# Optimization experiments

Measured on AMD Instinct MI355X. Metric: run time of the kernel, lower is better.

Reference implementation:

```python
"""Hybrid decoder layer with parallel head groups (Hymba-style), DEPTH layers.

Per layer:
  h = RMSNorm_pre(x)
  one combined input projection h @ W_in, columns partitioned among head groups:
    group A (chunked gMLP spatial gating, 4 channel groups x 128): u, v
    group B (sliding-window GQA with sinks + T5 relative bias, 4 q heads / 2 kv heads x 64): q, k, v
    group C (cross-attention into 256 memory tokens, 4 heads x 64): q
    SiLU gate path z of the full mixing width (Mamba-style widening)
  y = concat(A, B, C) * silu(z);  x = x + RMSNorm_post(y @ W_out)
Inputs: x (BATCH, SEQ, D_MODEL), mem (BATCH, MEM_LEN, D_MODEL) plus per-layer weights
stacked on a leading DEPTH axis and one relative-bias table shared by all layers.
Output: (BATCH, SEQ, D_MODEL).
"""
import jax, jax.numpy as jnp
from jax import lax
import numpy as np

D_MODEL = 1024
BATCH = 16
SEQ = 2048
DEPTH = 1

MEM_LEN = 256
HEAD_DIM = 64
CHUNK = 128
A_GROUPS = 4
A_WIDTH = D_MODEL // 2
A_GROUP_W = A_WIDTH // A_GROUPS
SWA_HEADS = 4
SWA_KV_HEADS = 2
SWA_WIDTH = SWA_HEADS * HEAD_DIM
SWA_KV_WIDTH = SWA_KV_HEADS * HEAD_DIM
WINDOW = 128
MEM_HEADS = 4
MEM_WIDTH = MEM_HEADS * HEAD_DIM
MIX_WIDTH = A_WIDTH + SWA_WIDTH + MEM_WIDTH
IN_WIDTH = 2 * A_WIDTH + SWA_WIDTH + 2 * SWA_KV_WIDTH + MEM_WIDTH + MIX_WIDTH
N_BUCKETS = 32
MAX_DISTANCE = 128
EPS = 1e-6
NEG = -1e30


def rms_norm(x, g):
    xf = x.astype(jnp.float32)
    y = xf * lax.rsqrt(jnp.mean(xf * xf, axis=-1, keepdims=True) + EPS)
    return (y * g.astype(jnp.float32)).astype(x.dtype)


def t5_causal_buckets(dist):
    n = np.maximum(dist, 0)
    max_exact = N_BUCKETS // 2
    large = max_exact + (np.log(np.maximum(n, 1) / max_exact) / np.log(MAX_DISTANCE / max_exact)
                         * (N_BUCKETS - max_exact)).astype(np.int32)
    large = np.minimum(large, N_BUCKETS - 1)
    return np.where(n < max_exact, n, large).astype(np.int32)


def chunked_spatial_gating(u, v, v_g, v_b, w_s, b_s):
    b, s, _ = u.shape
    nc = s // CHUNK
    vg = v.reshape(b, s, A_GROUPS, A_GROUP_W).astype(jnp.float32)
    mu = jnp.mean(vg, axis=-1, keepdims=True)
    var = jnp.mean(jnp.square(vg - mu), axis=-1, keepdims=True)
    vg = (vg - mu) * lax.rsqrt(var + EPS)
    vg = vg * v_g.reshape(A_GROUPS, A_GROUP_W).astype(jnp.float32) + v_b.reshape(A_GROUPS, A_GROUP_W).astype(jnp.float32)
    vc = vg.astype(v.dtype).reshape(b, nc, CHUNK, A_GROUPS, A_GROUP_W)
    causal = jnp.tril(jnp.ones((CHUNK, CHUNK), dtype=w_s.dtype))
    w = w_s * causal[None]
    sv = jnp.einsum('gts,bnsgc->bntgc', w, vc) + b_s.T[None, None, :, :, None]
    return u * sv.reshape(b, s, A_WIDTH)


def sliding_window_attention(q, k, v, sinks, rel_bias):
    b, s, hq, dh = q.shape
    nb = s // CHUNK
    g = hq // SWA_KV_HEADS
    qb = q.reshape(b, nb, CHUNK, SWA_KV_HEADS, g, dh)

    def band(t):
        tb = t.reshape(b, nb, CHUNK, SWA_KV_HEADS, dh)
        prev = jnp.pad(tb, ((0, 0), (1, 0), (0, 0), (0, 0), (0, 0)))[:, :-1]
        return jnp.concatenate([prev, tb], axis=2)

    kb, vb = band(k), band(v)
    logits = jnp.einsum('bnqhgd,bnjhd->bnhgqj', qb, kb).astype(jnp.float32) * (dh ** -0.5)

    qi = np.arange(CHUNK)[:, None]
    kj = np.arange(2 * CHUNK)[None, :]
    dist = qi + CHUNK - kj
    blk = np.arange(nb)[:, None, None]
    valid = (dist >= 0) & (dist < WINDOW) & (blk * CHUNK + kj - CHUNK >= 0)
    buckets = t5_causal_buckets(dist)
    bias = rel_bias.astype(jnp.float32)[buckets]
    bias = jnp.transpose(bias, (2, 0, 1)).reshape(SWA_KV_HEADS, g, CHUNK, 2 * CHUNK)

    logits = jnp.where(valid[None, :, None, None], logits + bias[None, None], NEG)
    sink = sinks.astype(jnp.float32).reshape(1, 1, SWA_KV_HEADS, g, 1, 1)
    m = jnp.maximum(jnp.max(logits, axis=-1, keepdims=True), sink)
    p = jnp.exp(logits - m)
    probs = p / (jnp.sum(p, axis=-1, keepdims=True) + jnp.exp(sink - m))
    out = jnp.einsum('bnhgqj,bnjhd->bnqhgd', probs.astype(v.dtype), vb)
    return out.reshape(b, s, hq * dh)


def memory_cross_attention(q, mem_k, mem_v):
    b, s, h, dh = q.shape
    logits = jnp.einsum('bshd,bmhd->bhsm', q, mem_k).astype(jnp.float32) * (dh ** -0.5)
    probs = jax.nn.softmax(logits, axis=-1)
    out = jnp.einsum('bhsm,bmhd->bshd', probs.astype(mem_v.dtype), mem_v)
    return out.reshape(b, s, h * dh)


def setup_inputs(seed: int = 0) -> dict:
    key = jax.random.key(seed)
    ks = jax.random.split(key, 16)
    f32 = jnp.float32
    x = jax.random.normal(ks[0], (BATCH, SEQ, D_MODEL), f32)
    mem = jax.random.normal(ks[1], (BATCH, MEM_LEN, D_MODEL), f32)
    pre_norm_g = 1.0 + 0.05 * jax.random.normal(ks[2], (DEPTH, D_MODEL), f32)
    post_norm_g = 1.0 + 0.05 * jax.random.normal(ks[3], (DEPTH, D_MODEL), f32)
    mem_norm_g = 1.0 + 0.05 * jax.random.normal(ks[4], (DEPTH, D_MODEL), f32)
    w_in = jax.random.normal(ks[5], (DEPTH, D_MODEL, IN_WIDTH), f32) * D_MODEL ** -0.5
    w_mem_kv = jax.random.normal(ks[6], (DEPTH, D_MODEL, 2 * MEM_WIDTH), f32) * D_MODEL ** -0.5
    v_norm_g = 1.0 + 0.05 * jax.random.normal(ks[7], (DEPTH, A_WIDTH), f32)
    v_norm_b = 0.02 * jax.random.normal(ks[8], (DEPTH, A_WIDTH), f32)
    w_spatial = jax.random.normal(ks[9], (DEPTH, A_GROUPS, CHUNK, CHUNK), f32) * CHUNK ** -0.5
    b_spatial = 1.0 + 0.1 * jax.random.normal(ks[10], (DEPTH, A_GROUPS, CHUNK), f32)
    attn_sinks = 0.5 * jax.random.normal(ks[11], (DEPTH, SWA_HEADS), f32)
    rel_bias = 0.5 * jax.random.normal(ks[12], (N_BUCKETS, SWA_HEADS), f32)
    w_out = jax.random.normal(ks[13], (DEPTH, MIX_WIDTH, D_MODEL), f32) * MIX_WIDTH ** -0.5
    return {"x": x, "mem": mem, "pre_norm_g": pre_norm_g, "post_norm_g": post_norm_g,
            "mem_norm_g": mem_norm_g, "w_in": w_in, "w_mem_kv": w_mem_kv,
            "v_norm_g": v_norm_g, "v_norm_b": v_norm_b, "w_spatial": w_spatial,
            "b_spatial": b_spatial, "attn_sinks": attn_sinks, "rel_bias": rel_bias,
            "w_out": w_out}


def reference(x, mem, pre_norm_g, post_norm_g, mem_norm_g, w_in, w_mem_kv, v_norm_g, v_norm_b,
              w_spatial, b_spatial, attn_sinks, rel_bias, w_out):
    b, s, _ = x.shape
    m_len = mem.shape[1]
    split_at = np.cumsum([A_WIDTH, A_WIDTH, SWA_WIDTH, SWA_KV_WIDTH, SWA_KV_WIDTH, MEM_WIDTH]).tolist()
    for layer in range(DEPTH):
        h = rms_norm(x, pre_norm_g[layer])
        proj = h @ w_in[layer]
        a_u, a_v, sq, sk, sv, mq, z = jnp.split(proj, split_at, axis=-1)

        y_a = chunked_spatial_gating(jax.nn.gelu(a_u), jax.nn.gelu(a_v), v_norm_g[layer],
                                     v_norm_b[layer], w_spatial[layer], b_spatial[layer])

        y_b = sliding_window_attention(sq.reshape(b, s, SWA_HEADS, HEAD_DIM),
                                       sk.reshape(b, s, SWA_KV_HEADS, HEAD_DIM),
                                       sv.reshape(b, s, SWA_KV_HEADS, HEAD_DIM),
                                       attn_sinks[layer], rel_bias)

        mkv = rms_norm(mem, mem_norm_g[layer]) @ w_mem_kv[layer]
        mk, mv = jnp.split(mkv, 2, axis=-1)
        y_c = memory_cross_attention(mq.reshape(b, s, MEM_HEADS, HEAD_DIM),
                                     mk.reshape(b, m_len, MEM_HEADS, HEAD_DIM),
                                     mv.reshape(b, m_len, MEM_HEADS, HEAD_DIM))

        y = jnp.concatenate([y_a, y_b, y_c], axis=-1) * jax.nn.silu(z)
        x = x + rms_norm(y @ w_out[layer], post_norm_g[layer])
    return x
```

## Files before the change

kernel.hip:

```cpp
#include <hip/hip_runtime.h>
#include <cstdio>
#include <cstdint>

namespace pg8 {
#define PG8_LAS __attribute__((address_space(3)))
typedef unsigned short bf16_t;
typedef short bf16x8 __attribute__((ext_vector_type(8)));
typedef float f32x4 __attribute__((ext_vector_type(4)));
typedef unsigned u32x4 __attribute__((ext_vector_type(4)));
constexpr int BM = 256, BK = 64, HALF = 128, HTB = HALF * BK * 2, STAGE_BYTES = 8 * HTB, NXCD = 8, WGM = 8;

__host__ __device__ __forceinline__ int lds_byte(int r, int c) { const int st = (r >> 4) * 2 + (c >> 5), rr = r & 15, cc = c & 31, ob = rr * 64 + cc * 2; return st * 1024 + (ob ^ (((ob >> 9) & 1) << 5)); }
__host__ __device__ __forceinline__ void stage_rc(int b, int& R, int& C) { const int st = b / 1024, sb = b % 1024, swz = sb ^ (((sb >> 9) & 1) << 5); R = (st >> 1) * 16 + swz / 64; C = (st & 1) * 32 + (swz % 64) / 2; }
__host__ __device__ __forceinline__ int perm32(int rho) { const int n = rho >> 4, i = rho & 15; return 8 * (i >> 2) + 4 * n + (i & 3); }

struct Unit { int pm, pn; };
struct Gemm { const bf16_t* A; const bf16_t* Bt; int M, N, K; };

struct StaticOrder {
    int nM, nN, nwg, G, c, wgm;
    __host__ __device__ void init(int M, int N, int G_, int c_, int wgm_ = WGM) { nM = M / BM; nN = N / BM; nwg = nM * nN; G = G_; c = c_; wgm = wgm_; }
    __host__ __device__ void map(int wgid, Unit& u) const {
        { const int q = nwg / NXCD, r = nwg % NXCD, xcd = wgid % NXCD, off = wgid / NXCD; wgid = (xcd < r ? xcd * (q + 1) : r * (q + 1) + (xcd - r) * q) + off; }
        const int nig = wgm * nN, gid = wgid / nig, fm = gid * wgm, gsz = (nM - fm) < wgm ? (nM - fm) : wgm;
// ... 197 lines not shown
typedef float f32x2 __attribute__((ext_vector_type(2)));
__device__ __forceinline__ f32x2 sigmoid_mul_pk(f32x2 x, f32x2 tneg) {
    f32x2 e; e.x = __builtin_amdgcn_exp2f(tneg.x); e.y = __builtin_amdgcn_exp2f(tneg.y);
    const f32x2 d = e + 1.0f; f32x2 r; r.x = __builtin_amdgcn_rcpf(d.x); r.y = __builtin_amdgcn_rcpf(d.y);
    return x * r;
}
__device__ __forceinline__ f32x2 gelu_tanh_pk(f32x2 x) { const f32x2 x2 = x * x; const f32x2 q = x2 * (-0.044715f * 1.5957691216057308f * LOG2E) + (-1.5957691216057308f * LOG2E); return sigmoid_mul_pk(x, x * q); }
__device__ __forceinline__ f32x2 silu_pk(f32x2 x) { return sigmoid_mul_pk(x, x * (-LOG2E)); }
__device__ __forceinline__ float wave_sum(float v) {
#pragma unroll
    for (int o = 1; o < 64; o <<= 1) v += __shfl_xor(v, o);
    return v;
}

#define XB_TMO      128
#define XB_XCNT(j)  (256  + 64 * (j))
#define XB_XSUB(j)  (1280 + 64 * (j))
#define XB_XGEN(j)  (2304 + 64 * (j))
#define XB_TOP      3328
#define XB_TOPGEN   3392
#define XCD_BAR_WORDS 3456
#define XB_SPIN_CAP (1u << 18)
__device__ __forceinline__ unsigned xb_ld(unsigned* p)              { return __hip_atomic_load(p, __ATOMIC_RELAXED, __HIP_MEMORY_SCOPE_AGENT); }
__device__ __forceinline__ unsigned xb_add(unsigned* p, unsigned v) { return __hip_atomic_fetch_add(p, v, __ATOMIC_RELAXED, __HIP_MEMORY_SCOPE_AGENT); }
__device__ __forceinline__ unsigned xb_xcc_id() { return (unsigned)__builtin_amdgcn_s_getreg((3 << 11) | 20) & 0xFu; }
#define XB_SPIN(cond, bar) do { unsigned _sp = 0; while (cond) { __builtin_amdgcn_s_sleep(1); \
    if ((++_sp & 255u) == 0u) { if (xb_ld(&(bar)[XB_TMO])) break; if (_sp > XB_SPIN_CAP) { atomicAdd(&(bar)[XB_TMO], 1u); break; } } } } while (0)
struct XcdBarrier { unsigned* bar; unsigned x; volatile LAS unsigned* st; unsigned n; };
__device__ __forceinline__ XcdBarrier xcd_barrier_post(unsigned* bar, volatile LAS unsigned* st, unsigned n) {
    XcdBarrier b; b.bar = bar; b.x = xb_xcc_id(); b.st = st; b.n = n;
    if (threadIdx.x == 0) (void)xb_add(&bar[XB_XCNT(b.x)], 1u);
    return b;
}
__device__ __forceinline__ void xcd_barrier_complete(unsigned* bar, unsigned x, unsigned G, unsigned& nloc, unsigned& nx) {
    unsigned sum, cnt, mine, sp = 0u;
    for (;;) {
        sum = 0u; cnt = 0u; mine = 0u;
#pragma unroll
        for (unsigned j = 0; j < 16; ++j) { const unsigned c = xb_ld(&bar[XB_XCNT(j)]); sum += c; cnt += (c > 0u) ? 1u : 0u; mine = (j == x) ? c : mine; }
        if (sum == G) break;
        __builtin_amdgcn_s_sleep(1);
        if ((++sp & 255u) == 0u) { if (xb_ld(&bar[XB_TMO])) break; if (sp > XB_SPIN_CAP) { atomicAdd(&bar[XB_TMO], 1u); break; } }
    }
    nloc = mine > 0u ? mine : 1u; nx = cnt > 0u ? cnt : 1u;
}
__device__ __forceinline__ void xcd_barrier(const XcdBarrier& b) {
    asm volatile("s_waitcnt vmcnt(0)" ::: "memory");
    __syncthreads();
    if (threadIdx.x == 0) {
        unsigned* bar = b.bar;
        __builtin_amdgcn_s_waitcnt(0);
        unsigned nloc = b.st[0], nx = b.st[1];
        if (nloc == 0u) { xcd_barrier_complete(bar, b.x, b.n, nloc, nx); b.st[0] = nloc; b.st[1] = nx; }
        const unsigned old = xb_add(&bar[XB_XSUB(b.x)], 1u);
        const unsigned gen = old / nloc;
        if (old + 1u == (gen + 1u) * nloc) {
            __builtin_amdgcn_fence(__ATOMIC_RELEASE, "agent");
            asm volatile("s_waitcnt vmcnt(0)" ::: "memory");
            const unsigned og = xb_add(&bar[XB_TOP], 1u);
            const unsigned tg = og / nx;
            if (og + 1u == (tg + 1u) * nx) xb_add(&bar[XB_TOPGEN], 1u);
            else XB_SPIN(xb_ld(&bar[XB_TOPGEN]) == tg, bar);
            __builtin_amdgcn_fence(__ATOMIC_ACQUIRE, "agent");
            xb_add(&bar[XB_XGEN(b.x)], 1u);
            asm volatile("s_waitcnt vmcnt(0)" ::: "memory");
        } else {
            XB_SPIN(xb_ld(&bar[XB_XGEN(b.x)]) == gen, bar);
            __builtin_amdgcn_fence(__ATOMIC_ACQUIRE, "agent");
            asm volatile("s_waitcnt vmcnt(0)" ::: "memory");
        }
    }
    __syncthreads();
}

struct Args {
    const float *x, *mem, *g_pre, *g_post, *g_mem, *w_in, *w_mkv, *vg, *vb, *wsp, *bsp, *sinks, *relb, *w_out;
    float* out; unsigned char* ws;
};

__device__ __forceinline__ void p0_transpose_item(const float* W, int K, int N, bf16_t* WT, int row_off, LAS float* scr, int item, int lane) {
    const int nblk = N / 32, kb = item / nblk, nb = item % nblk, k0 = 64 * kb, n0 = 32 * nb;
    float wv[32];
#pragma unroll
    for (int i = 0; i < 32; ++i) wv[i] = __builtin_nontemporal_load(&W[(size_t)(k0 + 2 * i + (lane >> 5)) * N + n0 + (lane & 31)]);
#pragma unroll
    for (int i = 0; i < 32; ++i) scr[(2 * i + (lane >> 5)) * 33 + (lane & 31)] = wv[i];
    LDS_WAIT(); asm volatile("" ::: "memory");
    const int c = lane & 7;
#pragma unroll
    for (int j = 0; j < 4; ++j) { const int n = (lane >> 3) + 8 * j; const LAS float* s = scr + (8 * c) * 33 + n;
        v4u o; o.x = pk2(s[0 * 33], s[1 * 33]); o.y = pk2(s[2 * 33], s[3 * 33]); o.z = pk2(s[4 * 33], s[5 * 33]); o.w = pk2(s[6 * 33], s[7 * 33]);
        *(GAS v4u*)(WT + (size_t)(row_off + n0 + n) * K + k0 + 8 * c) = o; }
    LDS_WAIT(); asm volatile("" ::: "memory");
}
template <int NB> __device__ __forceinline__ void rms_rows_to_bf16(const float* src, const float* g, bf16_t* dst, int m0, int m1, int step, int lane) {
    if (m0 >= m1) return;
    const int mlast = m0 + ((m1 - 1 - m0) / step) * step;
    const GAS f32x4* gr = (const GAS f32x4*)g + lane;
    f32x4 gg[4];
#pragma unroll
    for (int j = 0; j < 4; ++j) gg[j] = gr[64 * j];
    f32x4 v[NB][4], nx[NB][4];
#pragma unroll
    for (int i = 0; i < NB; ++i) { const int mr = m0 + i * step < mlast ? m0 + i * step : mlast; const GAS f32x4* xr = (const GAS f32x4*)(src + (size_t)mr * D_MODEL) + lane;
#pragma unroll
        for (int j = 0; j < 4; ++j) v[i][j] = __builtin_nontemporal_load(&xr[64 * j]); }
    for (int m = m0; m < m1; m += NB * step) {
#pragma unroll
        for (int i = 0; i < NB; ++i) { const int mn = m + (NB + i) * step, mr = mn < mlast ? mn : mlast; const GAS f32x4* xr = (const GAS f32x4*)(src + (size_t)mr * D_MODEL) + lane;
#pragma unroll
            for (int j = 0; j < 4; ++j) nx[i][j] = __builtin_nontemporal_load(&xr[64 * j]); }
#pragma unroll
        for (int i = 0; i < NB; ++i) {
            const int mi = m + i * step;
            float s = 0.f;
#pragma unroll
            for (int j = 0; j < 4; ++j) s += (v[i][j].x * v[i][j].x + v[i][j].y * v[i][j].y) + (v[i][j].z * v[i][j].z + v[i][j].w * v[i][j].w);
            const float r = rsqrtf(wave_sum(s) * (1.f / D_MODEL) + EPS);
            if (mi < m1) {
                GAS v2u* o8 = (GAS v2u*)(dst + (size_t)mi * D_MODEL) + lane;
#pragma unroll
                for (int j = 0; j < 4; ++j) { v2u w; w.x = pk2(v[i][j].x * r * gg[j].x, v[i][j].y * r * gg[j].y); w.y = pk2(v[i][j].z * r * gg[j].z, v[i][j].w * r * gg[j].w); o8[64 * j] = w; }
            }
        }
#pragma unroll
        for (int i = 0; i < NB; ++i)
#pragma unroll
            for (int j = 0; j < 4; ++j) v[i][j] = nx[i][j];
    }
}

struct EpiProj {
    static constexpr bool PERM = true;
    bf16_t* PROJ; bf16_t* MKV; int pm_base, mem_pm0, mem_b0;
    template <int ACT> __device__ __forceinline__ void tile(const pg8::f32x4 (&acc)[2][2][4][2], bf16_t* b0, bf16_t* b1, int pitch) const {
#pragma unroll
        for (int ai = 0; ai < 2; ++ai)
#pragma unroll
            for (int m = 0; m < 4; ++m) { const size_t ro = (size_t)(ai * 128 + m * 16) * pitch;
#pragma unroll
                for (int bj = 0; bj < 2; ++bj) { f32x2 p[4];
#pragma unroll
                    for (int e = 0; e < 2; ++e) { p[e] = (f32x2){acc[ai][bj][m][0][2 * e], acc[ai][bj][m][0][2 * e + 1]}; p[2 + e] = (f32x2){acc[ai][bj][m][1][2 * e], acc[ai][bj][m][1][2 * e + 1]}; }
#pragma unroll
                    for (int e = 0; e < 4; ++e) { if (ACT == 1) p[e] = gelu_tanh_pk(p[e]); else if (ACT == 2) p[e] = p[e] * QSCALE; else if (ACT == 3) p[e] = silu_pk(p[e]); }
                    pg8::u32x4 w; w.x = pg8::cvt_pk_bf16(p[0].x, p[0].y); w.y = pg8::cvt_pk_bf16(p[1].x, p[1].y); w.z = pg8::cvt_pk_bf16(p[2].x, p[2].y); w.w = pg8::cvt_pk_bf16(p[3].x, p[3].y);
                    __builtin_nontemporal_store(w, (pg8::u32x4*)((bj ? b1 : b0) + ro)); } }
    }
    __device__ __forceinline__ void operator()(const pg8::f32x4 (&acc)[2][2][4][2], const pg8::Unit& u, int wr, int wc, int fr, int fq) const {
        const int c128 = wc * 32 + 8 * fq, c64 = (wc & 1) * 32 + 8 * fq, k64 = wc >> 1;
        if (u.pn < 11) {
            const size_t row = (size_t)(pm_base + u.pm) * 256 + wr * 64 + fr;
            if (u.pn < 4) {
                bf16_t* base = PROJ + (u.pn < 2 ? PU_OFF : PV_OFF) + (size_t)(2 * (u.pn & 1)) * MT * 128 + row * 128 + c128;
                tile<1>(acc, base, base + MT * 128, 128);
            } else if (u.pn == 4 || u.pn == 6) {
                bf16_t* base = PROJ + (u.pn == 4 ? PQ_OFF : PMQ_OFF) + (size_t)k64 * MT * 64 + row * 64 + c64;
                tile<2>(acc, base, base + 2 * MT * 64, 64);
            } else if (u.pn == 5) {
                bf16_t* base = PROJ + PK_OFF + (size_t)k64 * MT * 64 + row * 64 + c64;
                tile<0>(acc, base, base + (PVV_OFF - PK_OFF), 64);
            } else {
                bf16_t* base = PROJ + PZ_OFF + (size_t)(4 * (u.pn - 7) + k64) * MT * 64 + row * 64 + c64;
                tile<3>(acc, base, base + 2 * MT * 64, 64);
            }
        } else {
            const int b = mem_b0 + (u.pm - mem_pm0); const size_t key = (size_t)wr * 64 + fr;
            bf16_t* base = MKV + (u.pn - 11) * MV_OFF + ((size_t)(b * 4 + k64) * MEM_LEN + key) * 64 + c64;
            tile<0>(acc, base, base + (size_t)2 * MEM_LEN * 64, 64);
        }
    }
};
struct EpiOut {
    static constexpr bool PERM = true;
    bf16_t* O; float* SSP; int pm_base;
    __device__ __forceinline__ void operator()(const pg8::f32x4 (&acc)[2][2][4][2], const pg8::Unit& u, int wr, int wc, int fr, int fq) const {
        const int row0 = (pm_base + u.pm) * 256 + wr * 64 + fr, col0 = u.pn * 256 + wc * 32 + 8 * fq;
#pragma unroll
        for (int ai = 0; ai < 2; ++ai)
#pragma unroll
            for (int m = 0; m < 4; ++m) { const int row = row0 + ai * 128 + m * 16; bf16_t* rowp = O + (size_t)row * D_MODEL + col0; float ss = 0.f;
#pragma unroll
                for (int bj = 0; bj < 2; ++bj) { const pg8::f32x4 v0 = acc[ai][bj][m][0], v1 = acc[ai][bj][m][1];
                    ss += (v0[0] * v0[0] + v0[1] * v0[1]) + (v0[2] * v0[2] + v0[3] * v0[3]) + (v1[0] * v1[0] + v1[1] * v1[1]) + (v1[2] * v1[2] + v1[3] * v1[3]);
                    pg8::u32x4 w; w.x = pg8::cvt_pk_bf16(v0[0], v0[1]); w.y = pg8::cvt_pk_bf16(v0[2], v0[3]); w.z = pg8::cvt_pk_bf16(v1[0], v1[1]); w.w = pg8::cvt_pk_bf16(v1[2], v1[3]);
                    *(pg8::u32x4*)(rowp + bj * 128) = w; }
                ss += __shfl_xor(ss, 16); ss += __shfl_xor(ss, 32);
                if (fq == 0) SSP[(size_t)row * 16 + u.pn * 4 + wc] = ss; }
    }
};

__device__ __forceinline__ int t5_bucket(int n) {
    if (n < 16) return n;
    int l = 16 + (int)(__logf((float)n * (1.f / 16.f)) * (16.f / 2.0794415416798357f));
    return l < 31 ? l : 31;
}

namespace mix {
typedef short bf16x8 __attribute__((ext_vector_type(8)));
typedef short s16x4 __attribute__((ext_vector_type(4)));
typedef float f32x16 __attribute__((ext_vector_type(16)));
typedef unsigned u32x4 __attribute__((ext_vector_type(4)));
typedef float f32x2_t __attribute__((ext_vector_type(2))); typedef __bf16 bf16x2_t __attribute__((ext_vector_type(2)));
constexpr int L1_OFF = 33280, STG_OFF = 66560, STG_WAVE = 8192, BIAS_OFF = 132096  , WSF_OFF = 136192, BSP_OFF = 138752  , VGB_OFF = 140800  ;
constexpr int SWA_VSTR = 256 * 64 + 64;
constexpr int X_KH = 16384, X_VH = 16512, X_VSTR = 128 * 64 + 64;
constexpr int G_GRP = 16640, G_CSTR = 64 * 64 + 64;

__device__ __forceinline__ int crow(int r, int hi) { return (r & 3) + 8 * (r >> 2) + 4 * hi; }
__device__ __forceinline__ s16x4 vtr(const LAS unsigned char* p) { return __builtin_bit_cast(s16x4, __builtin_amdgcn_ds_read_tr16_b64_v4i16((LAS s16x4*)p)); }
__device__ __forceinline__ unsigned cvtpk(float lo, float hi) { f32x2_t v = {lo, hi}; bf16x2_t b = __builtin_convertvector(v, bf16x2_t); return __builtin_bit_cast(unsigned, b); }
__device__ __forceinline__ u32x4 mul8(u32x4 a, u32x4 b) { u32x4 r;
#pragma unroll
    for (int e = 0; e < 4; ++e) r[e] = cvtpk(bflo(a[e]) * bflo(b[e]), bfhi(a[e]) * bfhi(b[e]));
    return r; }
__device__ __forceinline__ u32x4 mul8x3(u32x4 a, u32x4 b, u32x4 c) { u32x4 r;
#pragma unroll
    for (int e = 0; e < 4; ++e) r[e] = cvtpk(bflo(a[e]) * bflo(b[e]) * bflo(c[e]), bfhi(a[e]) * bfhi(b[e]) * bfhi(c[e]));
    return r; }

__device__ __forceinline__ f32x16 qk_block(const LAS unsigned char* Kt, int key0, const bf16x8 (&qf)[4], int r32, int hi, f32x16 s) {
    const int key = key0 + r32, sw = (key >> 1) & 7; const LAS unsigned char* kr = Kt + key * 128;
#pragma unroll
    for (int d0 = 0; d0 < 4; ++d0) { const bf16x8 kf = *(const LAS bf16x8*)(kr + (((2 * d0 + hi) ^ sw) << 4)); s = __builtin_amdgcn_mfma_f32_32x32x16_bf16(kf, qf[d0], s, 0, 0, 0); }
    return s;
}
__device__ __forceinline__ void pv_block(f32x16 (&o)[2], const f32x16& p, const LAS unsigned char* Vt, int vstr, int key0, int lane) {
    const LAS unsigned char* vb = Vt + (key0 + 4 * (lane >> 5) + ((lane >> 2) & 3)) * 64 + ((lane >> 4) & 1) * 32 + (lane & 3) * 8;
#pragma unroll
    for (int s = 0; s < 2; ++s) {
        u32x4 pw; pw[0] = cvtpk(p[8 * s + 0], p[8 * s + 1]); pw[1] = cvtpk(p[8 * s + 2], p[8 * s + 3]); pw[2] = cvtpk(p[8 * s + 4], p[8 * s + 5]); pw[3] = cvtpk(p[8 * s + 6], p[8 * s + 7]);
        const bf16x8 pa = __builtin_bit_cast(bf16x8, pw);
#pragma unroll
        for (int dblk = 0; dblk < 2; ++dblk) {
            const s16x4 lo = vtr(vb + dblk * vstr + s * 1024), hi4 = vtr(vb + dblk * vstr + s * 1024 + 512);
            const bf16x8 vf = {lo[0], lo[1], lo[2], lo[3], hi4[0], hi4[1], hi4[2], hi4[3]};
            o[dblk] = __builtin_amdgcn_mfma_f32_32x32x16_bf16(pa, vf, o[dblk], 0, 0, 0);
        }
    }
}
struct TileSrc { const bf16_t* p; long s_hi; };
__device__ __forceinline__ void load_half(u32x4 (&r)[4], const TileSrc t, int tid) {
    const bf16_t* p = t.p + (long)tid * 8;
#pragma unroll
    for (int it = 0; it < 4; ++it) r[it] = *(const u32x4*)(p + (it >> 1) * t.s_hi + (it & 1) * 4096);
}
__device__ __forceinline__ void write_k(const u32x4 (&r)[4], LAS unsigned char* L, bool zero_lo, int tid) {
    const int ch = tid & 7, kl = tid >> 3; LAS unsigned char* d = L + kl * 128 + ((ch ^ ((kl >> 1) & 7)) << 4);
    const unsigned keep = zero_lo ? 0u : 0xffffffffu;
#pragma unroll
    for (int it = 0; it < 4; ++it) { u32x4 v = r[it]; if (it < 2) { v[0] &= keep; v[1] &= keep; v[2] &= keep; v[3] &= keep; } *(LAS u32x4*)(d + it * 8192) = v; }
}
__device__ __forceinline__ void write_v_swa(const u32x4 (&r)[4], LAS unsigned char* L, bool zero_lo, int tid) {
    const int ch = tid & 7, kl = tid >> 3; LAS unsigned char* d = L + (ch >> 2) * SWA_VSTR + kl * 64 + (ch & 3) * 16;
    const unsigned keep = zero_lo ? 0u : 0xffffffffu;
#pragma unroll
    for (int it = 0; it < 4; ++it) { u32x4 v = r[it]; if (it < 2) { v[0] &= keep; v[1] &= keep; v[2] &= keep; v[3] &= keep; } *(LAS u32x4*)(d + it * 4096) = v; }
}
__device__ __forceinline__ void write_v_x(const u32x4 (&r)[4], LAS unsigned char* L, int tid) {
    const int ch = tid & 7, kl = tid >> 3; LAS unsigned char* d = L + (ch >> 2) * X_VSTR + kl * 64 + (ch & 3) * 16;
#pragma unroll
    for (int it = 0; it < 4; ++it) *(LAS u32x4*)(d + (it >> 1) * X_VH + (it & 1) * 4096) = r[it];
}
__device__ __forceinline__ float row16_sum(float v) {
    v += __shfl_xor(v, 1); v += __shfl_xor(v, 2); v += __shfl_xor(v, 4); v += __shfl_xor(v, 8);
    return v;
}
__device__ __forceinline__ void write_g(const u32x4 (&r)[4], LAS unsigned char* L, const LAS float* vgb, int gp, int tid) {
    const int ch = tid & 15;
#pragma unroll
    for (int it = 0; it < 4; ++it) { const int gl = it >> 1, srow = (it & 1) * 32 + (tid >> 4), g = 2 * gp + gl;
        float v[8];
#pragma unroll
        for (int e = 0; e < 4; ++e) { v[2 * e] = bflo(r[it][e]); v[2 * e + 1] = bfhi(r[it][e]); }
        const float mu = row16_sum(((v[0] + v[1]) + (v[2] + v[3])) + ((v[4] + v[5]) + (v[6] + v[7]))) * (1.f / 128.f); float sq = 0.f;
#pragma unroll
        for (int e = 0; e < 8; ++e) { v[e] -= mu; sq += v[e] * v[e]; }
        const float rs = rsqrtf(row16_sum(sq) * (1.f / 128.f) + EPS);
        const LAS f32x4* gq = (const LAS f32x4*)(vgb + g * 128 + ch * 8); const LAS f32x4* bq = (const LAS f32x4*)(vgb + 512 + g * 128 + ch * 8);
        const f32x4 g0 = gq[0], g1 = gq[1], b0 = bq[0], b1 = bq[1];
        u32x4 w;
        w[0] = cvtpk(v[0] * rs * g0[0] + b0[0], v[1] * rs * g0[1] + b0[1]); w[1] = cvtpk(v[2] * rs * g0[2] + b0[2], v[3] * rs * g0[3] + b0[3]);
        w[2] = cvtpk(v[4] * rs * g1[0] + b1[0], v[5] * rs * g1[1] + b1[1]); w[3] = cvtpk(v[6] * rs * g1[2] + b1[2], v[7] * rs * g1[3] + b1[3]);
        *(LAS u32x4*)(L + gl * G_GRP + (ch >> 2) * G_CSTR + srow * 64 + (ch & 3) * 16) = w; }
}
__device__ __forceinline__ void attn_out(const f32x16 (&o)[2], float rinv_q, LAS unsigned char* stg, LAS float* wsf, const u32x4 (&zv)[4], bf16_t* yrow0, int lane) {
    const int r32 = lane & 31, hi = lane >> 5;
    if (hi == 0) wsf[r32] = rinv_q;
    LDS_WAIT();
    LAS bf16_t* st = (LAS bf16_t*)stg;
#pragma unroll
    for (int r = 0; r < 16; ++r) { const int q = crow(r, hi); const float ri = wsf[q];
        st[q * 64 + r32] = (bf16_t)f2bf(o[0][r] * ri); st[q * 64 + 32 + r32] = (bf16_t)f2bf(o[1][r] * ri); }
    LDS_WAIT();
#pragma unroll
    for (int i = 0; i < 4; ++i) { const int row = i * 8 + (lane >> 3), ch = lane & 7;
        const u32x4 v = *(const LAS u32x4*)(stg + row * 128 + ch * 16);
        *(u32x4*)(yrow0 + (size_t)row * D_MODEL + ch * 8) = mul8(v, zv[i]); }
    LDS_WAIT();
}
__device__ __forceinline__ void load_z4(u32x4 (&zv)[4], const bf16_t* zrow0, int lane) {
#pragma unroll
    for (int i = 0; i < 4; ++i) zv[i] = __builtin_nontemporal_load((const u32x4*)(zrow0 + (size_t)(i * 8 + (lane >> 3)) * 64 + (lane & 7) * 8));
}
__device__ __forceinline__ void load_q4(bf16x8 (&q)[4], const bf16_t* qp) {
#pragma unroll
    for (int d0 = 0; d0 < 4; ++d0) q[d0] = *(const bf16x8*)(qp + 16 * d0);
}

__device__ __forceinline__ void mix_unit(int unit, LAS unsigned char* lds, const bf16_t* __restrict__ PROJ, const bf16_t* __restrict__ MKV, const bf16_t* __restrict__ WSP, bf16_t* __restrict__ Y, int tid, int wave) {
    const int b = unit >> 4, n = unit & 15, rb = wave & 3, wh = wave >> 2;
    const size_t row0 = (size_t)b * SEQ + (size_t)n * CHUNK;
    const size_t wrow0 = row0 + 32 * rb;
    LAS unsigned char* const L0 = lds; LAS unsigned char* const L1 = lds + L1_OFF;
    LAS unsigned char* stg = lds + STG_OFF + wave * STG_WAVE;
    LAS float* wsf = (LAS float*)(lds + WSF_OFF) + wave * 64;
    const LAS float* btab = (const LAS float*)(lds + BIAS_OFF);
    const LAS float* bstab = (const LAS float*)(lds + BSP_OFF);
    const LAS float* vgb = (const LAS float*)(lds + VGB_OFF);
    const int tid_in = tid;
    const bool first = (n == 0);
#define MIX_BAR() asm volatile("s_waitcnt lgkmcnt(0)\n\ts_barrier" ::: "memory")
#define MIX_LANES() int tid = tid_in; asm volatile("" : "+v"(tid)); const int lane = tid & 63, r32 = lane & 31, hi = lane >> 5; const size_t qoff = (wrow0 + r32) * 64 + 8 * hi;
    auto tile_src = [&](int j) -> TileSrc {
        TileSrc t; j = j > 15 ? 15 : j;
        if (j < 4) { t.p = PROJ + ((j & 1) ? PVV_OFF : PK_OFF) + (size_t)(j >> 1) * MT * 64 + ((long)row0 - 128) * 64; t.s_hi = 8192; }
        else if (j < 12) { const int x = j - 4, st = x >> 1; t.p = MKV + ((x & 1) ? MV_OFF : 0) + ((size_t)(b * 4 + 2 * (st >> 1)) * MEM_LEN + (st & 1) * 128) * 64; t.s_hi = (long)MEM_LEN * 64; }
        else { const int y = j - 12; t.p = PROJ + PV_OFF + (size_t)(2 * (y >> 1)) * MT * 128 + (row0 + (y & 1) * 64) * 128; t.s_hi = (long)MT * 128; }
        return t; };
    u32x4 R0[4], R1[4]; bf16x8 qf[4];
    { MIX_LANES();
      load_half(R0, tile_src(0), tid); load_q4(qf, PROJ + PQ_OFF + (size_t)wh * MT * 64 + qoff);
      MIX_BAR();
      write_k(R0, L0, first, tid);
      load_half(R1, tile_src(1), tid); load_half(R0, tile_src(2), tid); }

#pragma unroll 1
    for (int kvh = 0; kvh < 2; ++kvh) {
        const int h = 2 * kvh + wh, j = 2 * kvh;
        f32x16 s[5]; float rinv; u32x4 zv[4];
        { MIX_LANES(); (void)qoff;
          MIX_BAR();
          write_v_swa(R1, L1, first, tid);
          load_z4(zv, PROJ + PZ_OFF + (size_t)(8 + h) * MT * 64 + wrow0 * 64, lane);
          load_half(R1, tile_src(j + 3), tid);
#pragma unroll
          for (int t = 0; t < 5; ++t) {
              const LAS float* tb = btab + ((first && rb + t < 4) ? 4 : h) * 192 + (31 - r32 + 4 * hi);
#pragma unroll
              for (int r = 0; r < 16; ++r) s[t][r] = tb[32 * t + (r & 3) + 8 * (r >> 2)];
          }
#pragma unroll
          for (int t = 0; t < 5; ++t) s[t] = qk_block(L0, 32 * (rb + t), qf, r32, hi, s[t]);
          const float sink2 = btab[5 * 192 + h]; float m = sink2;
#pragma unroll
          for (int t = 0; t < 5; ++t)
#pragma unroll
              for (int r = 0; r < 16; ++r) m = fmaxf(m, s[t][r]);
          m = fmaxf(m, __shfl_xor(m, 32));
          float l = 0.f;
#pragma unroll
          for (int t = 0; t < 5; ++t)
#pragma unroll
              for (int r = 0; r < 16; ++r) { const float p = __builtin_amdgcn_exp2f(s[t][r] - m); s[t][r] = p; l += p; }
          l += __shfl_xor(l, 32);
          rinv = __builtin_amdgcn_rcpf(l + __builtin_amdgcn_exp2f(sink2 - m)); }
        { MIX_LANES();
          MIX_BAR();
          write_k(R0, L0, kvh == 0 && first, tid);
          load_q4(qf, PROJ + (kvh == 0 ? PQ_OFF + (size_t)(2 + wh) * MT * 64 : PMQ_OFF + (size_t)wh * MT * 64) + qoff);
          load_half(R0, tile_src(j + 4), tid);
          f32x16 o[2] = {};
#pragma unroll
          for (int t = 0; t < 5; ++t) pv_block(o, s[t], L1, SWA_VSTR, 32 * (rb + t), lane);
          attn_out(o, rinv, stg, wsf, zv, Y + wrow0 * D_MODEL + 512 + h * 64, lane); }
    }
    {
        float m = -INFINITY, l = 0.f; f32x16 o[2] = {};
#pragma unroll 1
        for (int st = 0; st < 4; ++st) {
            const int hp = st >> 1, half = st & 1, h = 2 * hp + wh, j = 4 + 2 * st;
            f32x16 s[4]; float f; u32x4 zv[4];
            { MIX_LANES(); (void)qoff;
              if (half == 0) { m = -INFINITY; l = 0.f; o[0] = (f32x16){}; o[1] = (f32x16){}; }
              MIX_BAR();
              write_v_x(R1, L1, tid);
              load_z4(zv, PROJ + PZ_OFF + (size_t)(12 + h) * MT * 64 + wrow0 * 64, lane);
              load_half(R1, tile_src(j + 3), tid);
              const LAS unsigned char* Kt = L0 + wh * X_KH;
#pragma unroll
              for (int t = 0; t < 4; ++t) s[t] = qk_block(Kt, 32 * t, qf, r32, hi, (f32x16){});
              float mloc = -INFINITY;
#pragma unroll
              for (int t = 0; t < 4; ++t)
#pragma unroll
                  for (int r = 0; r < 16; ++r) mloc = fmaxf(mloc, s[t][r]);
              mloc = fmaxf(mloc, __shfl_xor(mloc, 32));
              const float mn = fmaxf(m, mloc); f = __builtin_amdgcn_exp2f(m - mn);
              float ls = 0.f;
#pragma unroll
              for (int t = 0; t < 4; ++t)
#pragma unroll
                  for (int r = 0; r < 16; ++r) { const float p = __builtin_amdgcn_exp2f(s[t][r] - mn); s[t][r] = p; ls += p; }
              ls += __shfl_xor(ls, 32);
              l = l * f + ls; m = mn; }
            { MIX_LANES();
              MIX_BAR();
              if (st < 3) write_k(R0, L0, false, tid); else write_g(R0, L0, vgb, 0, tid);
              load_q4(qf, PROJ + PMQ_OFF + (size_t)(2 * (st < 3 ? ((st + 1) >> 1) : hp) + wh) * MT * 64 + qoff);
              load_half(R0, tile_src(j + 4), tid);
              if (half == 1) {
                  if (hi == 0) wsf[r32] = f;
                  LDS_WAIT();
#pragma unroll
                  for (int r = 0; r < 16; ++r) { const float fr = wsf[crow(r, hi)]; o[0][r] *= fr; o[1][r] *= fr; }
                  LDS_WAIT();
              }
              const LAS unsigned char* Vt = L1 + wh * X_VH;
#pragma unroll
              for (int t = 0; t < 4; ++t) pv_block(o, s[t], Vt, X_VSTR, 32 * t, lane);
              if (half == 1) attn_out(o, __builtin_amdgcn_rcpf(l), stg, wsf, zv, Y + wrow0 * D_MODEL + 768 + h * 64, lane); }
        }
    }
#pragma unroll 1
    for (int gp = 0; gp < 2; ++gp) {
        const int g = 2 * gp + wh, nks = 2 * rb + 2, j = 12 + 2 * gp;
        f32x16 acc[4] = {}; u32x4 uv[8], zv[8]; bf16x8 af[8];
        { MIX_LANES(); (void)qoff;
          const bf16_t* wrow = WSP + ((size_t)(g * 128 + 32 * rb + r32)) * 128 + 8 * hi;
#pragma unroll
          for (int ks = 0; ks < 8; ++ks) af[ks] = *(const bf16x8*)(wrow + 16 * ks);
          MIX_BAR();
          write_g(R1, L1, vgb, gp, tid);
#pragma unroll
          for (int i = 0; i < 8; ++i) { const size_t row = wrow0 + i * 4 + (lane >> 4); const int ch = lane & 15;
              uv[i] = __builtin_nontemporal_load((const u32x4*)(PROJ + PU_OFF + (size_t)g * MT * 128 + row * 128 + ch * 8));
              zv[i] = __builtin_nontemporal_load((const u32x4*)(PROJ + PZ_OFF + (size_t)(2 * g + (ch >> 3)) * MT * 64 + row * 64 + (ch & 7) * 8)); }
          load_half(R1, tile_src(j + 3), tid);
          const LAS unsigned char* tb = L0 + wh * G_GRP + (8 * hi + ((lane >> 2) & 3)) * 64 + ((lane >> 4) & 1) * 32 + (lane & 3) * 8;
#pragma unroll
          for (int ks = 0; ks < 4; ++ks) if (ks < nks) {
#pragma unroll
              for (int cb = 0; cb < 4; ++cb) {
                  const s16x4 lo = vtr(tb + cb * G_CSTR + ks * 1024), hi4 = vtr(tb + cb * G_CSTR + ks * 1024 + 256);
                  const bf16x8 bfv = {lo[0], lo[1], lo[2], lo[3], hi4[0], hi4[1], hi4[2], hi4[3]};
                  acc[cb] = __builtin_amdgcn_mfma_f32_32x32x16_bf16(af[ks], bfv, acc[cb], 0, 0, 0);
              }
          } }
        { MIX_LANES(); (void)qoff;
          MIX_BAR();
          if (gp == 0) write_g(R0, L0, vgb, 1, tid);
          load_half(R0, tile_src(j + 4), tid);
          const LAS unsigned char* tb = L1 + wh * G_GRP + (8 * hi + ((lane >> 2) & 3)) * 64 + ((lane >> 4) & 1) * 32 + (lane & 3) * 8;
#pragma unroll
          for (int ks = 4; ks < 8; ++ks) if (ks < nks) {
#pragma unroll
              for (int cb = 0; cb < 4; ++cb) {
                  const s16x4 lo = vtr(tb + cb * G_CSTR + (ks - 4) * 1024), hi4 = vtr(tb + cb * G_CSTR + (ks - 4) * 1024 + 256);
                  const bf16x8 bfv = {lo[0], lo[1], lo[2], lo[3], hi4[0], hi4[1], hi4[2], hi4[3]};
                  acc[cb] = __builtin_amdgcn_mfma_f32_32x32x16_bf16(af[ks], bfv, acc[cb], 0, 0, 0);
              }
          }
          LAS bf16_t* st = (LAS bf16_t*)stg;
#pragma unroll
          for (int r = 0; r < 16; ++r) { const int t = crow(r, hi); const float bs = bstab[g * 128 + 32 * rb + t];
#pragma unroll
              for (int cb = 0; cb < 4; ++cb) st[t * 128 + cb * 32 + r32] = (bf16_t)f2bf(acc[cb][r] + bs); }
          LDS_WAIT();
#pragma unroll
          for (int i = 0; i < 8; ++i) { const int row = i * 4 + (lane >> 4), ch = lane & 15;
              const u32x4 sv = *(const LAS u32x4*)(stg + row * 256 + ch * 16);
              *(u32x4*)(Y + (wrow0 + row) * D_MODEL + g * 128 + ch * 8) = mul8x3(sv, uv[i], zv[i]); }
          LDS_WAIT(); }
    }
    { MIX_BAR(); }
#undef MIX_LANES
#undef MIX_BAR
}
}

__global__ void __launch_bounds__(NWAVES * 64, 2) hymba_fwd(Args args) {
    extern __shared__ __attribute__((aligned(16))) unsigned char lds_raw[];
    LAS unsigned char* lds = (LAS unsigned char*)lds_raw;
    volatile LAS unsigned* MISC = (volatile LAS unsigned*)(lds + MISC_OFF);
    const int tid = threadIdx.x, lane = tid & 63, wave = __builtin_amdgcn_readfirstlane(tid >> 6);
    const int G = gridDim.x; const int bx = blockIdx.x; const int vcu = (G % 8 == 0) ? (bx % 8) * (G / 8) + bx / 8 : bx;
    unsigned char* ws = args.ws;
    unsigned* ctl = (unsigned*)(ws + WS_CTL);
    bf16_t* WIN_T = (bf16_t*)(ws + WS_WIN); bf16_t* WOUT_T = (bf16_t*)(ws + WS_WOUT); bf16_t* WSP = (bf16_t*)(ws + WS_WSP); float* SSP = (float*)(ws + WS_SSP);
    bf16_t* XN = (bf16_t*)(ws + WS_XN); bf16_t* PROJ = (bf16_t*)(ws + WS_PROJ); bf16_t* MKV = (bf16_t*)(ws + WS_MKV); bf16_t* Y = (bf16_t*)(ws + WS_Y); bf16_t* O = (bf16_t*)(ws + WS_O);
    for (int u = tid; u < (LDS_BYTES - LDSCTL_OFF) / 4; u += NWAVES * 64) ((LAS unsigned*)(lds + LDSCTL_OFF))[u] = 0u;
    __syncthreads();
    const int NG = (G == 256) ? 2 : 1, Gg = G / NG, grp = bx / Gg, cg = bx - grp * Gg;
    const int vcug = (Gg % 8 == 0) ? (cg % 8) * (Gg / 8) + cg / 8 : cg;
    const int MH = M_TOK / NG, MMH = M_MEM / NG, row_base = grp * MH, pm_base = row_base / 256;
    XcdBarrier barG = xcd_barrier_post(ctl + CW_BAR, MISC + 8, (unsigned)G);
    XcdBarrier barH = barG;
    if (NG == 2) barH = xcd_barrier_post(ctl + CW_BAR + (1 + grp) * XCD_BAR_WORDS, MISC + 10, (unsigned)Gg);
    const int gw = vcu * NWAVES + wave, NGW = G * NWAVES, gwg = vcug * NWAVES + wave, NGWg = Gg * NWAVES;

    {
        rms_rows_to_bf16<4>(args.x, args.g_pre, XN, gw, MH, NGW, lane);
        rms_rows_to_bf16<2>(args.mem, args.g_mem, XN + (size_t)M_TOK * D_MODEL, gw, M_MEM, NGW, lane);
        LAS float* scr = (LAS float*)(lds + wave * 16384);
        constexpr int I_IN = (D_MODEL / 64) * (IN_WIDTH / 32), I_MKV = (D_MODEL / 64) * (MKV_W / 32), I_OUT = (D_MODEL / 64) * (D_MODEL / 32);
        for (int it = NGW - 1 - gw; it < I_IN + I_MKV + I_OUT; it += NGW) {
            int r = it;
            if (r < I_IN) { p0_transpose_item(args.w_in, D_MODEL, IN_WIDTH, WIN_T, 0, scr, r, lane); continue; } r -= I_IN;
            if (r < I_MKV) { p0_transpose_item(args.w_mkv, D_MODEL, MKV_W, WIN_T, IN_WIDTH, scr, r, lane); continue; } r -= I_MKV;
            p0_transpose_item(args.w_out, D_MODEL, D_MODEL, WOUT_T, 0, scr, r, lane);
        }
        for (int e = bx * 512 + tid; e < 4 * 128 * 128; e += G * 512) { const int s = e & 127, t = (e >> 7) & 127; WSP[e] = (bf16_t)f2bf(s <= t ? args.wsp[e] : 0.f); }
        xcd_barrier(barG);
    }
    if (grp == 1) {
        rms_rows_to_bf16<4>(args.x + (size_t)row_base * D_MODEL, args.g_pre, XN + (size_t)row_base * D_MODEL, gwg, MH, NGWg, lane);
        xcd_barrier(barH);
    }
    {
        pg8::Gemm g{XN + (size_t)row_base * D_MODEL, WIN_T, MH, IN_WIDTH + MKV_W, D_MODEL};
        pg8::MergedOrder S; S.S.init(MH, IN_WIDTH, Gg, cg, NG == 2 ? 4 : 8); S.eM = MMH / 256; S.eN = MKV_W / 256; S.ePm0 = (M_TOK + grp * MMH - row_base) / 256;
        EpiProj E{PROJ, MKV, pm_base, S.ePm0, grp * (BATCH / NG)};
        pg8::gemm_phase<EpiProj, pg8::MergedOrder, true, true>(lds, g, S, E);
        xcd_barrier(barH);
    }
    {
        for (int idx = tid; idx < 5 * 192; idx += NWAVES * 64) { const int h = idx / 192, dist = 159 - (idx % 192);
            ((LAS float*)(lds + mix::BIAS_OFF))[idx] = (h < 4 && dist >= 0 && dist < 128) ? args.relb[t5_bucket(dist) * 4 + h] * LOG2E : -INFINITY; }
        if (tid < 4) ((LAS float*)(lds + mix::BIAS_OFF))[5 * 192 + tid] = args.sinks[tid] * LOG2E;
        ((LAS float*)(lds + mix::BSP_OFF))[tid] = args.bsp[tid];
        ((LAS float*)(lds + mix::VGB_OFF))[tid] = args.vg[tid]; ((LAS float*)(lds + mix::VGB_OFF))[512 + tid] = args.vb[tid];
        __syncthreads();
        const int nu = BATCH * (SEQ / CHUNK) / NG;
        for (int u = vcug; u < nu; u += Gg) mix::mix_unit(grp * nu + u, lds, PROJ, MKV, WSP, Y, tid, wave);
        xcd_barrier(barH);
    }
    {
        pg8::Gemm g{Y + (size_t)row_base * D_MODEL, WOUT_T, MH, D_MODEL, D_MODEL};
        pg8::StaticOrder S; S.init(MH, D_MODEL, Gg, cg, NG == 2 ? 4 : 8);
        EpiOut E{O, SSP, pm_base};
        pg8::gemm_phase<EpiOut, pg8::StaticOrder, true, true>(lds, g, S, E);
        xcd_barrier(barH);
    }
    {
        const GAS f32x4* gp = (const GAS f32x4*)args.g_post + lane;
        f32x4 gg[4];
#pragma unroll
        for (int j = 0; j < 4; ++j) gg[j] = gp[64 * j];
        constexpr int NB = 4;
        const int m_end = row_base + MH;
        for (int m0 = row_base + gwg; m0 < m_end; m0 += NB * NGWg) {
            v2u ov[NB][4]; f32x4 xv[NB][4]; float ssp[NB];
#pragma unroll
            for (int i = 0; i < NB; ++i) { const int m = (m0 + i * NGWg < m_end) ? m0 + i * NGWg : m0;
// ... 40 lines not shown
```

Before: 419.2 us.

## Swap MFMA operand order to transpose accumulators and vectorize swizzled LDS staging

The PV and spatial-gating MFMAs now take their operands in swapped order, so each lane's accumulator holds consecutive output columns for a single row. That lets the epilogue apply the per-row normalizer or bias as a scalar and write packed bf16 pairs to LDS with an XOR swizzle, instead of 16 scalar bf16 stores plus a round trip through wsf to share per-row factors. The cross-attention rescale also becomes a direct vector multiply, removing an LDS barrier pair. Separately, nontemporal hints on the weight-transpose loads and projection-epilogue stores are dropped, which may change how that data is cached.

```diff
diff --git a/kernel.hip b/kernel.hip
--- a/kernel.hip
+++ b/kernel.hip
@@ -303,7 +303,7 @@
     const int nblk = N / 32, kb = item / nblk, nb = item % nblk, k0 = 64 * kb, n0 = 32 * nb;
     float wv[32];
 #pragma unroll
-    for (int i = 0; i < 32; ++i) wv[i] = __builtin_nontemporal_load(&W[(size_t)(k0 + 2 * i + (lane >> 5)) * N + n0 + (lane & 31)]);
+    for (int i = 0; i < 32; ++i) wv[i] = W[(size_t)(k0 + 2 * i + (lane >> 5)) * N + n0 + (lane & 31)];
 #pragma unroll
     for (int i = 0; i < 32; ++i) scr[(2 * i + (lane >> 5)) * 33 + (lane & 31)] = wv[i];
     LDS_WAIT(); asm volatile("" ::: "memory");
@@ -366,7 +366,7 @@
 #pragma unroll
                     for (int e = 0; e < 4; ++e) { if (ACT == 1) p[e] = gelu_tanh_pk(p[e]); else if (ACT == 2) p[e] = p[e] * QSCALE; else if (ACT == 3) p[e] = silu_pk(p[e]); }
                     pg8::u32x4 w; w.x = pg8::cvt_pk_bf16(p[0].x, p[0].y); w.y = pg8::cvt_pk_bf16(p[1].x, p[1].y); w.z = pg8::cvt_pk_bf16(p[2].x, p[2].y); w.w = pg8::cvt_pk_bf16(p[3].x, p[3].y);
-                    __builtin_nontemporal_store(w, (pg8::u32x4*)((bj ? b1 : b0) + ro)); } }
+                    *(pg8::u32x4*)((bj ? b1 : b0) + ro) = w; } }
     }
     __device__ __forceinline__ void operator()(const pg8::f32x4 (&acc)[2][2][4][2], const pg8::Unit& u, int wr, int wc, int fr, int fq) const {
         const int c128 = wc * 32 + 8 * fq, c64 = (wc & 1) * 32 + 8 * fq, k64 = wc >> 1;
@@ -421,7 +421,7 @@
 typedef short bf16x8 __attribute__((ext_vector_type(8)));
 typedef short s16x4 __attribute__((ext_vector_type(4)));
 typedef float f32x16 __attribute__((ext_vector_type(16)));
-typedef unsigned u32x4 __attribute__((ext_vector_type(4)));
+typedef unsigned u32x4 __attribute__((ext_vector_type(4))); typedef unsigned u32x2 __attribute__((ext_vector_type(2)));
 typedef float f32x2_t __attribute__((ext_vector_type(2))); typedef __bf16 bf16x2_t __attribute__((ext_vector_type(2)));
 constexpr int L1_OFF = 33280, STG_OFF = 66560, STG_WAVE = 8192, BIAS_OFF = 132096  , WSF_OFF = 136192, BSP_OFF = 138752  , VGB_OFF = 140800  ;
 constexpr int SWA_VSTR = 256 * 64 + 64;
@@ -456,7 +456,7 @@
         for (int dblk = 0; dblk < 2; ++dblk) {
             const s16x4 lo = vtr(vb + dblk * vstr + s * 1024), hi4 = vtr(vb + dblk * vstr + s * 1024 + 512);
             const bf16x8 vf = {lo[0], lo[1], lo[2], lo[3], hi4[0], hi4[1], hi4[2], hi4[3]};
-            o[dblk] = __builtin_amdgcn_mfma_f32_32x32x16_bf16(pa, vf, o[dblk], 0, 0, 0);
+            o[dblk] = __builtin_amdgcn_mfma_f32_32x32x16_bf16(vf, pa, o[dblk], 0, 0, 0);
         }
     }
 }
@@ -505,18 +505,18 @@
         w[2] = cvtpk(v[4] * rs * g1[0] + b1[0], v[5] * rs * g1[1] + b1[1]); w[3] = cvtpk(v[6] * rs * g1[2] + b1[2], v[7] * rs * g1[3] + b1[3]);
         *(LAS u32x4*)(L + gl * G_GRP + (ch >> 2) * G_CSTR + srow * 64 + (ch & 3) * 16) = w; }
 }
-__device__ __forceinline__ void attn_out(const f32x16 (&o)[2], float rinv_q, LAS unsigned char* stg, LAS float* wsf, const u32x4 (&zv)[4], bf16_t* yrow0, int lane) {
+__device__ __forceinline__ void attn_out(const f32x16 (&o)[2], float rinv, LAS unsigned char* stg, const u32x4 (&zv)[4], bf16_t* yrow0, int lane) {
     const int r32 = lane & 31, hi = lane >> 5;
-    if (hi == 0) wsf[r32] = rinv_q;
+    LAS unsigned char* wr = stg + r32 * 128 + hi * 8; const int sw = (r32 >> 1) & 7;
+#pragma unroll
+    for (int dblk = 0; dblk < 2; ++dblk)
+#pragma unroll
+        for (int rq = 0; rq < 4; ++rq) { u32x2 w; w[0] = cvtpk(o[dblk][4 * rq] * rinv, o[dblk][4 * rq + 1] * rinv); w[1] = cvtpk(o[dblk][4 * rq + 2] * rinv, o[dblk][4 * rq + 3] * rinv);
+            *(LAS u32x2*)(wr + (((dblk * 4 + rq) ^ sw) << 4)) = w; }
     LDS_WAIT();
-    LAS bf16_t* st = (LAS bf16_t*)stg;
-#pragma unroll
-    for (int r = 0; r < 16; ++r) { const int q = crow(r, hi); const float ri = wsf[q];
-        st[q * 64 + r32] = (bf16_t)f2bf(o[0][r] * ri); st[q * 64 + 32 + r32] = (bf16_t)f2bf(o[1][r] * ri); }
-    LDS_WAIT();
 #pragma unroll
     for (int i = 0; i < 4; ++i) { const int row = i * 8 + (lane >> 3), ch = lane & 7;
-        const u32x4 v = *(const LAS u32x4*)(stg + row * 128 + ch * 16);
+        const u32x4 v = *(const LAS u32x4*)(stg + row * 128 + ((ch ^ ((row >> 1) & 7)) << 4));
         *(u32x4*)(yrow0 + (size_t)row * D_MODEL + ch * 8) = mul8(v, zv[i]); }
     LDS_WAIT();
 }
@@ -535,7 +535,6 @@
     const size_t wrow0 = row0 + 32 * rb;
     LAS unsigned char* const L0 = lds; LAS unsigned char* const L1 = lds + L1_OFF;
     LAS unsigned char* stg = lds + STG_OFF + wave * STG_WAVE;
-    LAS float* wsf = (LAS float*)(lds + WSF_OFF) + wave * 64;
     const LAS float* btab = (const LAS float*)(lds + BIAS_OFF);
     const LAS float* bstab = (const LAS float*)(lds + BSP_OFF);
     const LAS float* vgb = (const LAS float*)(lds + VGB_OFF);
@@ -594,7 +593,7 @@
           f32x16 o[2] = {};
 #pragma unroll
           for (int t = 0; t < 5; ++t) pv_block(o, s[t], L1, SWA_VSTR, 32 * (rb + t), lane);
-          attn_out(o, rinv, stg, wsf, zv, Y + wrow0 * D_MODEL + 512 + h * 64, lane); }
+          attn_out(o, rinv, stg, zv, Y + wrow0 * D_MODEL + 512 + h * 64, lane); }
     }
     {
         float m = -INFINITY, l = 0.f; f32x16 o[2] = {};
@@ -630,17 +629,11 @@
               if (st < 3) write_k(R0, L0, false, tid); else write_g(R0, L0, vgb, 0, tid);
               load_q4(qf, PROJ + PMQ_OFF + (size_t)(2 * (st < 3 ? ((st + 1) >> 1) : hp) + wh) * MT * 64 + qoff);
               load_half(R0, tile_src(j + 4), tid);
-              if (half == 1) {
-                  if (hi == 0) wsf[r32] = f;
-                  LDS_WAIT();
-#pragma unroll
-                  for (int r = 0; r < 16; ++r) { const float fr = wsf[crow(r, hi)]; o[0][r] *= fr; o[1][r] *= fr; }
-                  LDS_WAIT();
-              }
+              if (half == 1) { o[0] *= f; o[1] *= f; }
               const LAS unsigned char* Vt = L1 + wh * X_VH;
 #pragma unroll
               for (int t = 0; t < 4; ++t) pv_block(o, s[t], Vt, X_VSTR, 32 * t, lane);
-              if (half == 1) attn_out(o, __builtin_amdgcn_rcpf(l), stg, wsf, zv, Y + wrow0 * D_MODEL + 768 + h * 64, lane); }
+              if (half == 1) attn_out(o, __builtin_amdgcn_rcpf(l), stg, zv, Y + wrow0 * D_MODEL + 768 + h * 64, lane); }
         }
     }
 #pragma unroll 1
@@ -665,7 +658,7 @@
               for (int cb = 0; cb < 4; ++cb) {
                   const s16x4 lo = vtr(tb + cb * G_CSTR + ks * 1024), hi4 = vtr(tb + cb * G_CSTR + ks * 1024 + 256);
                   const bf16x8 bfv = {lo[0], lo[1], lo[2], lo[3], hi4[0], hi4[1], hi4[2], hi4[3]};
-                  acc[cb] = __builtin_amdgcn_mfma_f32_32x32x16_bf16(af[ks], bfv, acc[cb], 0, 0, 0);
+                  acc[cb] = __builtin_amdgcn_mfma_f32_32x32x16_bf16(bfv, af[ks], acc[cb], 0, 0, 0);
               }
           } }
         { MIX_LANES(); (void)qoff;
@@ -679,18 +672,20 @@
               for (int cb = 0; cb < 4; ++cb) {
                   const s16x4 lo = vtr(tb + cb * G_CSTR + (ks - 4) * 1024), hi4 = vtr(tb + cb * G_CSTR + (ks - 4) * 1024 + 256);
                   const bf16x8 bfv = {lo[0], lo[1], lo[2], lo[3], hi4[0], hi4[1], hi4[2], hi4[3]};
-                  acc[cb] = __builtin_amdgcn_mfma_f32_32x32x16_bf16(af[ks], bfv, acc[cb], 0, 0, 0);
+                  acc[cb] = __builtin_amdgcn_mfma_f32_32x32x16_bf16(bfv, af[ks], acc[cb], 0, 0, 0);
               }
           }
-          LAS bf16_t* st = (LAS bf16_t*)stg;
-#pragma unroll
-          for (int r = 0; r < 16; ++r) { const int t = crow(r, hi); const float bs = bstab[g * 128 + 32 * rb + t];
-#pragma unroll
-              for (int cb = 0; cb < 4; ++cb) st[t * 128 + cb * 32 + r32] = (bf16_t)f2bf(acc[cb][r] + bs); }
+          const float bs = bstab[g * 128 + 32 * rb + r32];
+          LAS unsigned char* wr = stg + r32 * 256 + hi * 8; const int sw = r32 & 15;
+#pragma unroll
+          for (int cb = 0; cb < 4; ++cb)
+#pragma unroll
+              for (int rq = 0; rq < 4; ++rq) { u32x2 w; w[0] = cvtpk(acc[cb][4 * rq] + bs, acc[cb][4 * rq + 1] + bs); w[1] = cvtpk(acc[cb][4 * rq + 2] + bs, acc[cb][4 * rq + 3] + bs);
+                  *(LAS u32x2*)(wr + (((cb * 4 + rq) ^ sw) << 4)) = w; }
           LDS_WAIT();
 #pragma unroll
           for (int i = 0; i < 8; ++i) { const int row = i * 4 + (lane >> 4), ch = lane & 15;
-              const u32x4 sv = *(const LAS u32x4*)(stg + row * 256 + ch * 16);
+              const u32x4 sv = *(const LAS u32x4*)(stg + row * 256 + ((ch ^ (row & 15)) << 4));
               *(u32x4*)(Y + (wrow0 + row) * D_MODEL + g * 128 + ch * 8) = mul8x3(sv, uv[i], zv[i]); }
           LDS_WAIT(); }
     }
```

After: 410.6 us. 2.0% less time.
